# Kernel tuning notes

Hardware: AMD Instinct MI355X
Metric: run time of the kernel (lower is better)

The kernel has to match this reference:

```python
import math
import jax, jax.numpy as jnp
from jax import lax

D_MODEL = 2048
BATCH = 4
SEQ = 4096
DEPTH = 2

N_MIXERS = 4
GROUP_WIDTH = D_MODEL // N_MIXERS
N_HEADS_GLA = 4
N_HEADS_GDN = 4
N_POOL_GROUPS = 4
N_HEADS_FOX = 4
HEAD_DIM = GROUP_WIDTH // 4
GLA_KEY_DIM = HEAD_DIM // 2
GLA_GATE_RANK = 16
GLA_GATE_TAU = 16.0
GDN_CONV = 4
POOL_WINDOWS = (2, 4, 8, 16)
POOL_GROUP_DIM = GROUP_WIDTH // N_POOL_GROUPS
CHUNK = 64
FOX_BLOCK = 128
D_FF = 256 * int(math.ceil(8 * D_MODEL / 3 / 256))
FFN_CONV = 3
EPS = 1e-6

IN_SPLITS = (
    N_HEADS_GLA * GLA_KEY_DIM,
    N_HEADS_GLA * GLA_KEY_DIM,
    GROUP_WIDTH,
    GROUP_WIDTH,
    GLA_GATE_RANK,
    3 * GROUP_WIDTH,
    GROUP_WIDTH,
    N_HEADS_GDN,
    N_HEADS_GDN,
    GROUP_WIDTH,
    GROUP_WIDTH,
    GROUP_WIDTH,
    GROUP_WIDTH,
    N_HEADS_FOX,
)
IN_WIDTH = sum(IN_SPLITS)
SPLIT_IDX = tuple(sum(IN_SPLITS[:i + 1]) for i in range(len(IN_SPLITS) - 1))


def rmsnorm(x, w):
    xf = x.astype(jnp.float32)
    y = xf * lax.rsqrt(jnp.mean(xf * xf, axis=-1, keepdims=True) + EPS)
    return (y * w.astype(jnp.float32)).astype(x.dtype)


def l2norm(x):
    return x * lax.rsqrt(jnp.sum(x * x, axis=-1, keepdims=True) + EPS)


def causal_dwconv(x, w):
    width, T = w.shape[0], x.shape[1]
    xp = jnp.pad(x, ((0, 0), (width - 1, 0), (0, 0)))
    return sum(xp[:, j:j + T] * w[j] for j in range(width))


def gla_mixer(q, k, v, g_out, g_lr, w_lr, b_lr, norm_w):
    B, T, _ = q.shape
    H, dk, dv, C = N_HEADS_GLA, GLA_KEY_DIM, HEAD_DIM, CHUNK
    N = T // C
    logg = jax.nn.log_sigmoid(g_lr @ w_lr + b_lr) / GLA_GATE_TAU
    to_c = lambda t, d: jnp.transpose(t.reshape(B, N, C, H, d), (1, 0, 3, 2, 4))
    qc, kc, vc = to_c(q * dk ** -0.5, dk), to_c(k, dk), to_c(v, dv)
    bcum = jnp.cumsum(to_c(logg, dk), axis=3)
    causal = jnp.tril(jnp.ones((C, C), bool))[:, :, None]

    def step(S, inp):
        qi, ki, vi, bi = inp
        diff = bi[:, :, :, None, :] - bi[:, :, None, :, :]
        decay = jnp.exp(jnp.where(causal, diff, -jnp.inf))
        att = jnp.einsum('bhtd,bhsd,bhtsd->bhts', qi, ki, decay)
        o = jnp.einsum('bhts,bhsv->bhtv', att, vi) + jnp.einsum('bhtd,bhdv->bhtv', qi * jnp.exp(bi), S)
        blast = bi[:, :, -1:, :]
        S = S * jnp.exp(blast)[:, :, 0, :, None] + jnp.einsum('bhsd,bhsv->bhdv', ki * jnp.exp(blast - bi), vi)
        return S, o

    S0 = jnp.zeros((B, H, dk, dv), jnp.float32)
    _, o = lax.scan(step, S0, (qc, kc, vc, bcum))
    o = jnp.transpose(o, (1, 0, 3, 2, 4)).reshape(B, T, H, dv)
    o = rmsnorm(o, norm_w) * jax.nn.silu(g_out.reshape(B, T, H, dv))
    return o.reshape(B, T, H * dv)


def gated_deltanet_mixer(qkv, g_out, beta_in, a_in, conv_w, a_log, dt_bias, norm_w):
    B, T, _ = qkv.shape
    H, d, C = N_HEADS_GDN, HEAD_DIM, CHUNK
    N = T // C
    qkv = jax.nn.silu(causal_dwconv(qkv, conv_w))
    q, k, v = jnp.split(qkv, 3, axis=-1)
    q = l2norm(q.reshape(B, T, H, d)) * d ** -0.5
    k = l2norm(k.reshape(B, T, H, d))
    v = v.reshape(B, T, H, d)
    beta = jax.nn.sigmoid(beta_in)
    g = -jnp.exp(a_log) * jax.nn.softplus(a_in + dt_bias)
    to_c = lambda t: jnp.moveaxis(t.reshape(B, N, C, H, -1), 3, 1)
    qc, kc, vc = to_c(q), to_c(k), to_c(v)
    bc = to_c(beta[..., None])
    gcum = jnp.cumsum(to_c(g[..., None])[..., 0], axis=-1)
    incl = jnp.tril(jnp.ones((C, C), bool))
    strict = jnp.tril(jnp.ones((C, C), bool), -1)
    decay = jnp.exp(jnp.where(incl, gcum[..., :, None] - gcum[..., None, :], -jnp.inf))
    kbeta = kc * bc
    lmat = jnp.where(strict, jnp.einsum('bhnid,bhnjd->bhnij', kbeta, kc) * decay, 0.0)
    rhs = jnp.concatenate([vc * bc, kbeta * jnp.exp(gcum)[..., None]], axis=-1)
    sol = lax.linalg.triangular_solve(lmat + jnp.eye(C, dtype=lmat.dtype), rhs,
                                      left_side=True, lower=True, unit_diagonal=True)
    u, w = sol[..., :d], sol[..., d:]
    attn = jnp.einsum('bhnid,bhnjd->bhnij', qc, kc) * decay

    def step(S, inp):
        q_i, k_i, u_i, w_i, a_i, g_i = inp
        v_new = u_i - jnp.einsum('bhck,bhkv->bhcv', w_i, S)
        o = (jnp.einsum('bhck,bhkv->bhcv', q_i * jnp.exp(g_i)[..., None], S)
             + jnp.einsum('bhij,bhjv->bhiv', a_i, v_new))
        g_last = g_i[..., -1:]
        S = S * jnp.exp(g_last)[..., None] + jnp.einsum(
            'bhck,bhcv->bhkv', k_i * jnp.exp(g_last - g_i)[..., None], v_new)
        return S, o

    xs = tuple(jnp.moveaxis(t, 2, 0) for t in (qc, kc, u, w, attn, gcum))
    S0 = jnp.zeros((B, H, d, d), jnp.float32)
    _, o = lax.scan(step, S0, xs)
    o = jnp.moveaxis(jnp.moveaxis(o, 0, 2), 1, 3).reshape(B, T, H, d)
    o = rmsnorm(o, norm_w) * jax.nn.silu(g_out.reshape(B, T, H, d))
    return o.reshape(B, T, H * d)


def pool_mixer(u, w_grp, scale):
    B, T, Cw = u.shape
    cs = jnp.pad(jnp.cumsum(u, axis=1), ((0, 0), (1, 0), (0, 0)))
    pos = jnp.arange(1, T + 1, dtype=jnp.float32)
    outs = []
    for gi, win in enumerate(POOL_WINDOWS):
        sl = slice(gi * POOL_GROUP_DIM, (gi + 1) * POOL_GROUP_DIM)
        csg = cs[:, :, sl]
        lower = jnp.pad(csg[:, :T - win + 1], ((0, 0), (win - 1, 0), (0, 0)))
        mean = (csg[:, 1:] - lower) / jnp.minimum(pos, float(win))[None, :, None]
        outs.append(mean - u[:, :, sl])
    dlt = jnp.stack(outs, axis=2)
    y = jnp.einsum('btgc,gcd->btgd', dlt, w_grp).reshape(B, T, Cw)
    return y * scale


def forgetting_attention(q, k, v, f_in, f_bias):
    B, T, _ = q.shape
    H, d = N_HEADS_FOX, HEAD_DIM
    heads = lambda t: jnp.moveaxis(t.reshape(B, T, H, d), 2, 1)
    q, k, v = heads(q) * d ** -0.5, heads(k), heads(v)
    F = jnp.cumsum(jnp.moveaxis(jax.nn.log_sigmoid(f_in + f_bias), 2, 1), axis=-1)
    outs = []
    for i in range(T // FOX_BLOCK):
        s0, e = i * FOX_BLOCK, (i + 1) * FOX_BLOCK
        logits = (jnp.einsum('bhqd,bhkd->bhqk', q[:, :, s0:e], k[:, :, :e])
                  + F[:, :, s0:e, None] - F[:, :, None, :e])
        mask = jnp.arange(s0, e)[:, None] >= jnp.arange(e)[None, :]
        p = jax.nn.softmax(jnp.where(mask, logits, -jnp.inf), axis=-1)
        outs.append(jnp.einsum('bhqk,bhkd->bhqd', p, v[:, :, :e]))
    o = jnp.concatenate(outs, axis=2)
    return jnp.moveaxis(o, 1, 2).reshape(B, T, H * d)


def conv_ffn(h, w_gate, w_up, conv_w, conv_b, w_down):
    gate = causal_dwconv(h @ w_gate, conv_w) + conv_b
    return (jax.nn.silu(gate) * (h @ w_up)) @ w_down


def setup_inputs(seed: int = 0) -> dict:
    key = jax.random.key(seed)
    ks = iter(jax.random.split(key, 32))
    nrm = lambda shape, s: jax.random.normal(next(ks), shape, jnp.float32) * s
    L, D, F = DEPTH, D_MODEL, D_FF
    x = nrm((BATCH, SEQ, D), 1.0)
    c = nrm((BATCH, D), 1.0)
    w_mod = nrm((L, D, 6 * D), 0.5 * D ** -0.5)
    b_mod = nrm((L, 6 * D), 0.02)
    norm_mix = 1.0 + nrm((L, D), 0.1)
    norm_ffn = 1.0 + nrm((L, D), 0.1)
    w_in = nrm((L, D, IN_WIDTH), D ** -0.5)
    gla_w_lr = nrm((L, GLA_GATE_RANK, N_HEADS_GLA * GLA_KEY_DIM), GLA_GATE_RANK ** -0.5)
    gla_b_lr = nrm((L, N_HEADS_GLA * GLA_KEY_DIM), 0.1)
    gla_norm = 1.0 + nrm((L, HEAD_DIM), 0.1)
    gdn_conv = nrm((L, GDN_CONV, 3 * GROUP_WIDTH), GDN_CONV ** -0.5)
    gdn_a_log = jnp.log(jax.random.uniform(next(ks), (L, N_HEADS_GDN), jnp.float32, 1.0, 16.0))
    dt = jnp.exp(jax.random.uniform(next(ks), (L, N_HEADS_GDN), jnp.float32, math.log(1e-3), math.log(1e-1)))
    gdn_dt_bias = dt + jnp.log(-jnp.expm1(-dt))
    gdn_norm = 1.0 + nrm((L, HEAD_DIM), 0.1)
    pool_w = nrm((L, N_POOL_GROUPS, POOL_GROUP_DIM, POOL_GROUP_DIM), POOL_GROUP_DIM ** -0.5)
    pool_scale = 1.0 + nrm((L, GROUP_WIDTH), 0.1)
    fox_f_bias = 2.0 + nrm((L, N_HEADS_FOX), 0.5)
    w_out = nrm((L, D, D), D ** -0.5)
    ffn_w_gate = nrm((L, D, F), D ** -0.5)
    ffn_w_up = nrm((L, D, F), D ** -0.5)
    ffn_conv_w = nrm((L, FFN_CONV, F), FFN_CONV ** -0.5)
    ffn_conv_b = nrm((L, F), 0.02)
    ffn_w_down = nrm((L, F, D), F ** -0.5)
    norm_final = 1.0 + nrm((D,), 0.1)
    return {"x": x, "c": c, "w_mod": w_mod, "b_mod": b_mod, "norm_mix": norm_mix, "norm_ffn": norm_ffn,
            "w_in": w_in, "gla_w_lr": gla_w_lr, "gla_b_lr": gla_b_lr, "gla_norm": gla_norm,
            "gdn_conv": gdn_conv, "gdn_a_log": gdn_a_log, "gdn_dt_bias": gdn_dt_bias, "gdn_norm": gdn_norm,
            "pool_w": pool_w, "pool_scale": pool_scale, "fox_f_bias": fox_f_bias, "w_out": w_out,
            "ffn_w_gate": ffn_w_gate, "ffn_w_up": ffn_w_up, "ffn_conv_w": ffn_conv_w,
            "ffn_conv_b": ffn_conv_b, "ffn_w_down": ffn_w_down, "norm_final": norm_final}


def reference(x, c, w_mod, b_mod, norm_mix, norm_ffn, w_in, gla_w_lr, gla_b_lr, gla_norm,
              gdn_conv, gdn_a_log, gdn_dt_bias, gdn_norm, pool_w, pool_scale, fox_f_bias, w_out,
              ffn_w_gate, ffn_w_up, ffn_conv_w, ffn_conv_b, ffn_w_down, norm_final):
    B, T, D = x.shape
    f32 = lambda t: t.astype(jnp.float32)
    cond = jax.nn.silu(c)
    for l in range(DEPTH):
        mod = (cond @ w_mod[l] + b_mod[l]).reshape(B, 6, D)
        sh1, sc1, g1, sh2, sc2, g2 = [mod[:, i, None, :] for i in range(6)]

        h = rmsnorm(x, norm_mix[l]) * (1.0 + sc1) + sh1
        proj = f32(h @ w_in[l])
        (gla_q, gla_k, gla_v, gla_g, gla_lr, gdn_qkv, gdn_g, gdn_b, gdn_a,
         pool_u, fox_q, fox_k, fox_v, fox_f) = jnp.split(proj, SPLIT_IDX, axis=-1)
        y_a = gla_mixer(gla_q, gla_k, gla_v, gla_g, gla_lr, f32(gla_w_lr[l]), f32(gla_b_lr[l]), gla_norm[l])
        y_b = gated_deltanet_mixer(gdn_qkv, gdn_g, gdn_b, gdn_a, f32(gdn_conv[l]), f32(gdn_a_log[l]),
                                   f32(gdn_dt_bias[l]), gdn_norm[l])
        y_c = pool_mixer(pool_u, f32(pool_w[l]), f32(pool_scale[l]))
        y_d = forgetting_attention(fox_q, fox_k, fox_v, fox_f, f32(fox_f_bias[l]))
        y = jnp.concatenate([y_a, y_b, y_c, y_d], axis=-1).astype(x.dtype) @ w_out[l]
        x = x + g1 * y

        h = rmsnorm(x, norm_ffn[l]) * (1.0 + sc2) + sh2
        x = x + g2 * conv_ffn(h, ffn_w_gate[l], ffn_w_up[l], ffn_conv_w[l], ffn_conv_b[l], ffn_w_down[l])
    return rmsnorm(x, norm_final)
```

## Files before the change

kernel.hip:

```cpp
#include <hip/hip_runtime.h>
#include <hip/hip_cooperative_groups.h>
#include <cstdio>
#include <cstdint>
namespace cg = cooperative_groups;
#ifndef PG8_WGM
#define PG8_WGM 8
#endif
__device__ __forceinline__ int fresh_tid() { int t = threadIdx.x; asm volatile("" : "+v"(t)); return t; }
__device__ __forceinline__ int fresh_bid() { int t = blockIdx.x; asm volatile("" : "+s"(t)); return t; }
namespace pg8 {
#define PG8_LAS __attribute__((address_space(3)))
typedef unsigned short bf16_t;
typedef short bf16x8 __attribute__((ext_vector_type(8)));
typedef float f32x4 __attribute__((ext_vector_type(4)));
typedef unsigned u32x4 __attribute__((ext_vector_type(4)));
constexpr int BM = 256, BK = 64, HALF = 128, HTB = HALF * BK * 2  , STAGE_BYTES = 8 * HTB, NXCD = 8, WGM = PG8_WGM;

__host__ __device__ __forceinline__ int lds_byte(int r, int c) { const int st = (r >> 4) * 2 + (c >> 5), rr = r & 15, cc = c & 31, ob = rr * 64 + cc * 2; return st * 1024 + (ob ^ (((ob >> 9) & 1) << 5)); }
__host__ __device__ __forceinline__ void stage_rc(int b, int& R, int& C) { const int st = b / 1024, sb = b % 1024, swz = sb ^ (((sb >> 9) & 1) << 5); R = (st >> 1) * 16 + swz / 64; C = (st & 1) * 32 + (swz % 64) / 2; }
__host__ __device__ __forceinline__ int perm32(int rho) { const int n = rho >> 4, i = rho & 15; return 8 * (i >> 2) + 4 * n + (i & 3); }

struct Unit { int pm, pn; };
struct Gemm { const bf16_t* A; const bf16_t* Bt; int M, N, K; };

// ... 837 lines not shown
    bf16* Wt = QGt + 64 * PQ;
    bf16* K2Tt = Wt + 64 * PQ;
    bf16* ATTt = K2Tt + DK * 80;
    bf16* UTt = ATTt + 64 * 80;
    bf16* Gt = UTt + 128 * 80;
    float* DECt = (float*)(Gt + 64 * 136);
    float* PART = DECt + DK;
    float* RINV = PART + 512;
    f32x4 S[DK / 16];
#pragma unroll
    for (int kb = 0; kb < DK / 16; ++kb) S[kb] = (f32x4){0.f, 0.f, 0.f, 0.f};
    u32x4v rq[NQ], rw[NQ], rk[NQ], ra, ru[2]; float rdec = 0.f;
#define SCAN_ISSUE(n_) do { const unsigned char* it_ = scr_base + (size_t)(bh * 64 + (n_)) * item_bytes; \
        _Pragma("unroll") for (int i = 0; i < NQ; ++i) { rq[i] = *(const u32x4v*)(it_ + O_QG + (size_t)(tid + 512 * i) * 16); if (DELTA) rw[i] = *(const u32x4v*)(it_ + O_W + (size_t)(tid + 512 * i) * 16); \
            rk[i] = *(const u32x4v*)(it_ + O_K2T + (size_t)(tid + 512 * i) * 16); } \
        ra = *(const u32x4v*)(it_ + O_ATT + (size_t)tid * 16); \
        ru[0] = *(const u32x4v*)(it_ + O_UT + (size_t)tid * 16); ru[1] = *(const u32x4v*)(it_ + O_UT + (size_t)(tid + 512) * 16); \
        if (tid < DK) rdec = DELTA ? dec[bh * 64 + (n_)] : dec[(size_t)(bh * 64 + (n_)) * 64 + tid]; } while (0)
    SCAN_ISSUE(0);
    for (int n = 0; n < 64; ++n) {
        LDSBAR();
#pragma unroll
        for (int i = 0; i < NQ; ++i) { const int p = tid + 512 * i;
            { const int r = p / (DK / 8), cp = p % (DK / 8); lds_put_perm(QGt + r * PQ, 8 * cp, rq[i]); if (DELTA) lds_put_perm(Wt + r * PQ, 8 * cp, rw[i]); }
            { const int r = p >> 3, cp = p & 7; lds_put_perm(K2Tt + r * 80, 8 * cp, rk[i]); } }
        { const int r = tid >> 3, cp = tid & 7; lds_put_perm(ATTt + r * 80, 8 * cp, ra); }
#pragma unroll
        for (int i = 0; i < 2; ++i) { const int p = tid + 512 * i; const int r = p >> 3, cp = p & 7; *(u32x4v*)(UTt + r * 80 + 8 * cp) = ru[i]; }
        if (tid < DK) DECt[tid] = rdec;
        LDSBAR();
        if (n + 1 < 64) SCAN_ISSUE(n + 1);
        const size_t row0 = (size_t)b * T + n * 64;
        bf16x8 Sf[DK / 32];
#pragma unroll
        for (int ks = 0; ks < DK / 32; ++ks) Sf[ks] = pack8(S[2 * ks], S[2 * ks + 1]);
        f32x4 vn[4], o[4];
        bf16x8 f0[8], f1[8];
        u32x2v uu[4];
#pragma unroll
        for (int mt = 0; mt < 4; ++mt) { uu[mt] = *(const u32x2v*)(UTt + (16 * wave + fr) * 80 + 16 * mt + 4 * fq); o[mt] = (f32x4){0.f, 0.f, 0.f, 0.f}; }
        if (DELTA) {
            f32x4 P[4];
#pragma unroll
            for (int mt = 0; mt < 4; ++mt) P[mt] = (f32x4){0.f, 0.f, 0.f, 0.f};
#pragma unroll
            for (int q = 0; q < 8; ++q) f0[q] = afrag_lin(Wt + (16 * (q & 3) + fr) * PQ, 32 * (q >> 2), fq);
            SB();
#pragma unroll
            for (int q = 0; q < 8; ++q) f1[q] = afrag_lin(Wt + (16 * (q & 3) + fr) * PQ, 32 * (2 + (q >> 2)), fq);
            SB();
#pragma unroll
            for (int q = 0; q < 8; ++q) P[q & 3] = MFMA16(f0[q], Sf[q >> 2], P[q & 3]);
            SB();
#pragma unroll
            for (int q = 0; q < 8; ++q) f0[q] = afrag_lin(QGt + (16 * (q & 3) + fr) * PQ, 32 * (q >> 2), fq);
            SB();
#pragma unroll
            for (int q = 0; q < 8; ++q) P[q & 3] = MFMA16(f1[q], Sf[2 + (q >> 2)], P[q & 3]);
            SB();
#pragma unroll
            for (int q = 0; q < 8; ++q) f1[q] = afrag_lin(QGt + (16 * (q & 3) + fr) * PQ, 32 * (2 + (q >> 2)), fq);
            SB();
#pragma unroll
            for (int q = 0; q < 8; ++q) o[q & 3] = MFMA16(f0[q], Sf[q >> 2], o[q & 3]);
            SB();
#pragma unroll
            for (int q = 0; q < 8; ++q) f0[q] = afrag_lin(ATTt + (16 * (q & 3) + fr) * 80, 32 * (q >> 2), fq);
            SB();
#pragma unroll
            for (int q = 0; q < 8; ++q) o[q & 3] = MFMA16(f1[q], Sf[2 + (q >> 2)], o[q & 3]);
#pragma unroll
            for (int mt = 0; mt < 4; ++mt) vn[mt] = (f32x4){bflo(uu[mt].x), bfhi(uu[mt].x), bflo(uu[mt].y), bfhi(uu[mt].y)} - P[mt];
        } else {
#pragma unroll
            for (int q = 0; q < 8; ++q) f1[q] = afrag_lin(QGt + (16 * (q & 3) + fr) * PQ, 32 * (q >> 2), fq);
            SB();
#pragma unroll
            for (int q = 0; q < 8; ++q) f0[q] = afrag_lin(ATTt + (16 * (q & 3) + fr) * 80, 32 * (q >> 2), fq);
            SB();
#pragma unroll
            for (int q = 0; q < 8; ++q) o[q & 3] = MFMA16(f1[q], Sf[q >> 2], o[q & 3]);
#pragma unroll
            for (int mt = 0; mt < 4; ++mt) vn[mt] = (f32x4){bflo(uu[mt].x), bfhi(uu[mt].x), bflo(uu[mt].y), bfhi(uu[mt].y)};
        }
        bf16x8 Vf[2];
        Vf[0] = pack8(vn[0], vn[1]); Vf[1] = pack8(vn[2], vn[3]);
        SB();
        constexpr int NKB = DK / 16, KG = (NKB * 2) / 8;
#pragma unroll
        for (int q = 0; q < 8; ++q) { const int t = q, kb = t % NKB, k2 = t / NKB; f1[q] = afrag_lin(K2Tt + (16 * kb + fr) * 80, 32 * k2, fq); }
        SB();
#pragma unroll
        for (int q = 0; q < 8; ++q) o[q & 3] = MFMA16(f0[q], Vf[q >> 2], o[q & 3]);
#pragma unroll
        for (int kb = 0; kb < NKB; ++kb) S[kb] = S[kb] * *(const f32x4*)(DECt + 16 * kb + 4 * fq);
        SB();
        if (KG == 2) {
#pragma unroll
            for (int q = 0; q < 8; ++q) { const int t = 8 + q, kb = t % NKB, k2 = t / NKB; f0[q] = afrag_lin(K2Tt + (16 * kb + fr) * 80, 32 * k2, fq); }
            SB();
        }
#pragma unroll
        for (int q = 0; q < 8; ++q) { const int t = q, kb = t % NKB, k2 = t / NKB; S[kb] = MFMA16(f1[q], Vf[k2], S[kb]); }
        if (KG == 2) {
            SB();
#pragma unroll
            for (int q = 0; q < 8; ++q) { const int t = 8 + q, kb = t % NKB, k2 = t / NKB; S[kb] = MFMA16(f0[q], Vf[k2], S[kb]); }
        }
#pragma unroll
        for (int mt = 0; mt < 4; ++mt)
#pragma unroll
            for (int j = 0; j < 4; ++j) Y[(row0 + 16 * mt + 4 * fq + j) * D + ycol + 16 * wave + fr] = bf1(o[mt][j]);
    }
#undef SCAN_ISSUE
    __syncthreads();
}

__device__ __forceinline__ void phase_mixnorm(const bf16* PROJ, const float* gla_norm, const float* gdn_norm, bf16* Y) {
    const int tid_ = fresh_tid(), wave = __builtin_amdgcn_readfirstlane(tid_ >> 6), lane = tid_ & 63;
    const int gw = fresh_bid() * 8 + wave, NGW = gridDim.x * 8;
    const int hh = lane >> 3, c16 = (lane & 7) * 16;
    const float* nw = (hh < 4 ? gla_norm : gdn_norm) + c16;
    float nwv[16];
#pragma unroll
    for (int e = 0; e < 16; e += 4) *(f32x4*)(nwv + e) = *(const f32x4*)(nw + e);
    const int gcol = (hh < 4 ? C_GLA_G : C_GDN_G) + (hh & 3) * 128 + c16;
#define MIX_LOAD(m_, Y0, Y1, G0, G1) do { const bf16* yp_ = Y + (size_t)(m_) * D + 16 * lane; const bf16* gp_ = PROJ + (size_t)(m_) * INP + gcol; \
        Y0 = *(const u32x4v*)yp_; Y1 = *(const u32x4v*)(yp_ + 8); G0 = *(const u32x4v*)gp_; G1 = *(const u32x4v*)(gp_ + 8); } while (0)
#define MIX_DO(m_, y0, y1, g0, g1) do { \
        float o[16], g[16]; \
        o[0] = bflo(y0.x); o[1] = bfhi(y0.x); o[2] = bflo(y0.y); o[3] = bfhi(y0.y); o[4] = bflo(y0.z); o[5] = bfhi(y0.z); o[6] = bflo(y0.w); o[7] = bfhi(y0.w); \
        o[8] = bflo(y1.x); o[9] = bfhi(y1.x); o[10] = bflo(y1.y); o[11] = bfhi(y1.y); o[12] = bflo(y1.z); o[13] = bfhi(y1.z); o[14] = bflo(y1.w); o[15] = bfhi(y1.w); \
        g[0] = bflo(g0.x); g[1] = bfhi(g0.x); g[2] = bflo(g0.y); g[3] = bfhi(g0.y); g[4] = bflo(g0.z); g[5] = bfhi(g0.z); g[6] = bflo(g0.w); g[7] = bfhi(g0.w); \
        g[8] = bflo(g1.x); g[9] = bfhi(g1.x); g[10] = bflo(g1.y); g[11] = bfhi(g1.y); g[12] = bflo(g1.z); g[13] = bfhi(g1.z); g[14] = bflo(g1.w); g[15] = bfhi(g1.w); \
        float ss = 0.f; \
        _Pragma("unroll") for (int e = 0; e < 16; ++e) ss += o[e] * o[e]; \
        ss += DPPF(ss, 0xB1, 0xf, false); ss += DPPF(ss, 0x4E, 0xf, false); ss += DPPF(ss, 0x141, 0xf, false);     \
        const float rinv = rsqrtf(ss * (1.f / 128.f) + EPS); \
        float y[16]; \
        _Pragma("unroll") for (int e = 0; e < 16; ++e) y[e] = o[e] * rinv * nwv[e] * siluf_(g[e]); \
        bf16* yp = Y + (size_t)(m_) * D + 16 * lane; \
        u32x4v w; w.x = pk2(y[0], y[1]); w.y = pk2(y[2], y[3]); w.z = pk2(y[4], y[5]); w.w = pk2(y[6], y[7]); \
        *(u32x4v*)yp = w; \
        w.x = pk2(y[8], y[9]); w.y = pk2(y[10], y[11]); w.z = pk2(y[12], y[13]); w.w = pk2(y[14], y[15]); \
        *(u32x4v*)(yp + 8) = w; } while (0)
    if (gw >= M) return;
    u32x4v ay0, ay1, ag0, ag1, by0, by1, bg0, bg1;
    MIX_LOAD(gw, ay0, ay1, ag0, ag1);
    for (int m = gw; m < M; m += 2 * NGW) {
        const bool hb = m + NGW < M, ha = m + 2 * NGW < M;
        if (hb) MIX_LOAD(m + NGW, by0, by1, bg0, bg1);
        MIX_DO(m, ay0, ay1, ag0, ag1);
        if (ha) MIX_LOAD(m + 2 * NGW, ay0, ay1, ag0, ag1);
        if (hb) MIX_DO(m + NGW, by0, by1, bg0, bg1);
    }
#undef MIX_LOAD
#undef MIX_DO
}

__device__ __forceinline__ void fox_item(int idx, const bf16* PROJ, const bf16* VT, const float* FCUM, bf16* Y, unsigned char* lds) {
    const int tid = fresh_tid(), wave = __builtin_amdgcn_readfirstlane(tid >> 6), lane = tid & 63, fr = lane & 15, fq = lane >> 4;
    const int qb = 31 - (idx >> 4), bh = idx & 15, b = bh >> 2, h = bh & 3, q0 = qb * 128;
    constexpr int FOXBUF = 64 * 144 * 2 + 128 * 80 * 2 + 256;
    const int qrow = q0 + 16 * wave + fr;
    bf16x8 Qf[4];
    {
        const bf16* qp = PROJ + ((size_t)b * T + qrow) * INP + C_FOX_Q + h * 128 + 8 * fq;
        const float sc = 0.08838834764831845f * LOG2E;
#pragma unroll
        for (int ks = 0; ks < 4; ++ks) { const u32x4v v = *(const u32x4v*)(qp + 32 * ks); u32x4v w;
            w.x = pk2(bflo(v.x) * sc, bfhi(v.x) * sc); w.y = pk2(bflo(v.y) * sc, bfhi(v.y) * sc); w.z = pk2(bflo(v.z) * sc, bfhi(v.z) * sc); w.w = pk2(bflo(v.w) * sc, bfhi(v.w) * sc);
            Qf[ks] = __builtin_bit_cast(bf16x8, w); }
    }
    const float* Fb = FCUM + (size_t)bh * T;
    const float Fref = Fb[q0];
    const int ntile = (q0 + 128) / 64;
    f32x4 O[8];
#pragma unroll
    for (int dt = 0; dt < 8; ++dt) O[dt] = (f32x4){0.f, 0.f, 0.f, 0.f};
    float mrun = -INFINITY, lsum = 0.f;
    u32x4v rkA[2], rvA[2], rkB[2], rvB[2]; float rfA = 0.f, rfB = 0.f;
#define FOX_ISSUE(kt_, rk, rv, rf) do { const int k0_ = (kt_) * 64; \
        _Pragma("unroll") for (int i = 0; i < 2; ++i) { const int p_ = tid + 512 * i; \
            rk[i] = *(const u32x4v*)(PROJ + ((size_t)b * T + k0_ + (p_ >> 4)) * INP + C_FOX_K + h * 128 + 8 * (p_ & 15)); \
            rv[i] = *(const u32x4v*)(VT + ((size_t)bh * 128 + (p_ >> 3)) * T + k0_ + 8 * (p_ & 7)); } \
        if (tid < 64) rf = (Fref - Fb[k0_ + tid]) * LOG2E; } while (0)
#define FOX_PUT(buf_, rk, rv, rf) do { bf16* Kw_ = (bf16*)(lds + (buf_) * FOXBUF); bf16* Vw_ = Kw_ + 64 * 144; float* Fw_ = (float*)(Vw_ + 128 * 80); \
        _Pragma("unroll") for (int i = 0; i < 2; ++i) { const int p_ = tid + 512 * i; \
            *(u32x4v*)(Kw_ + (p_ >> 4) * 144 + 8 * (p_ & 15)) = rk[i]; lds_put_perm(Vw_ + (p_ >> 3) * 80, 8 * (p_ & 7), rv[i]); } \
        if (tid < 64) Fw_[tid] = rf; } while (0)
#define FOX_STEP(kt_, rk, rv, rf) do { \
        if ((kt_) + 1 < ntile) FOX_PUT(((kt_) + 1) & 1, rk, rv, rf); \
        if ((kt_) + 3 < ntile) FOX_ISSUE((kt_) + 3, rk, rv, rf); \
        const bf16* Kt = (const bf16*)(lds + ((kt_) & 1) * FOXBUF); const bf16* VTt = Kt + 64 * 144; const float* Ft = (const float*)(VTt + 128 * 80); \
        const int k0 = (kt_) * 64; \
        if (k0 <= q0 + 16 * wave + 15) { \
            f32x4 s[4]; bf16x8 fa[8], fb[8]; \
            _Pragma("unroll") for (int q = 0; q < 8; ++q) fa[q] = *(const bf16x8*)(Kt + (16 * (q & 3) + fr) * 144 + 32 * (q >> 2) + 8 * fq); \
            SB(); \
            _Pragma("unroll") for (int q = 0; q < 8; ++q) fb[q] = *(const bf16x8*)(Kt + (16 * (q & 3) + fr) * 144 + 32 * (2 + (q >> 2)) + 8 * fq); \
            _Pragma("unroll") for (int t4 = 0; t4 < 4; ++t4) s[t4] = *(const f32x4*)(Ft + 16 * t4 + 4 * fq); \
            SB(); \
            _Pragma("unroll") for (int q = 0; q < 8; ++q) s[q & 3] = MFMA16(fa[q], Qf[q >> 2], s[q & 3]); \
            SB(); \
            _Pragma("unroll") for (int q = 0; q < 8; ++q) fa[q] = afrag_lin(VTt + (16 * q + fr) * 80, 0, fq); \
            SB(); \
            _Pragma("unroll") for (int q = 0; q < 8; ++q) s[q & 3] = MFMA16(fb[q], Qf[2 + (q >> 2)], s[q & 3]); \
            SB(); \
            _Pragma("unroll") for (int q = 0; q < 8; ++q) fb[q] = afrag_lin(VTt + (16 * q + fr) * 80, 32, fq); \
            SB(); \
            if (k0 + 63 > q0 + 16 * wave) { \
                _Pragma("unroll") for (int t4 = 0; t4 < 4; ++t4) \
                    _Pragma("unroll") for (int j = 0; j < 4; ++j) if (k0 + 16 * t4 + 4 * fq + j > qrow) s[t4][j] = -INFINITY; \
            } \
            float mx = -INFINITY; \
            _Pragma("unroll") for (int t4 = 0; t4 < 4; ++t4) mx = fmaxf(fmaxf(mx, fmaxf(s[t4][0], s[t4][1])), fmaxf(s[t4][2], s[t4][3])); \
            mx = fmaxf(mx, __shfl_xor(mx, 16)); mx = fmaxf(mx, __shfl_xor(mx, 32)); \
            const float mnew = fmaxf(mrun, mx); \
            const float alpha = __builtin_amdgcn_exp2f(mrun - mnew); \
            mrun = mnew; \
            float ps = 0.f; \
            _Pragma("unroll") for (int t4 = 0; t4 < 4; ++t4) \
                _Pragma("unroll") for (int j = 0; j < 4; ++j) { const float p = __builtin_amdgcn_exp2f(s[t4][j] - mnew); s[t4][j] = p; ps += p; } \
            lsum = lsum * alpha + ps; \
            bf16x8 Pf[2]; \
            Pf[0] = pack8(s[0], s[1]); Pf[1] = pack8(s[2], s[3]); \
            _Pragma("unroll") for (int dt = 0; dt < 8; ++dt) O[dt] = O[dt] * alpha; \
            _Pragma("unroll") for (int dt = 0; dt < 8; ++dt) O[dt] = MFMA16(fa[dt], Pf[0], O[dt]); \
            _Pragma("unroll") for (int dt = 0; dt < 8; ++dt) O[dt] = MFMA16(fb[dt], Pf[1], O[dt]); \
        } \
        LDSBAR(); } while (0)
    FOX_ISSUE(0, rkA, rvA, rfA);
    FOX_ISSUE(1, rkB, rvB, rfB);
    FOX_PUT(0, rkA, rvA, rfA);
    if (2 < ntile) FOX_ISSUE(2, rkA, rvA, rfA);
    LDSBAR();
    for (int kt = 0; kt < ntile; kt += 2) {
        FOX_STEP(kt, rkB, rvB, rfB);
        FOX_STEP(kt + 1, rkA, rvA, rfA);
    }
#undef FOX_ISSUE
#undef FOX_STEP
#undef FOX_PUT
    lsum += __shfl_xor(lsum, 16); lsum += __shfl_xor(lsum, 32);
    const float inv = 1.f / lsum;
    bf16* yp = Y + ((size_t)b * T + qrow) * D + 1536 + h * 128 + 4 * fq;
#pragma unroll
    for (int dt = 0; dt < 8; ++dt) { const f32x4 o = O[dt] * inv; u32x2v w; w.x = pk2(o.x, o.y); w.y = pk2(o.z, o.w); *(u32x2v*)(yp + 16 * dt) = w; }
    __syncthreads();
}

__device__ __forceinline__ void phase_act(const bf16* GU, const float* cw, const float* cb, bf16* ACT) {
    const size_t gt = (size_t)fresh_bid() * 512 + fresh_tid(), GT = (size_t)gridDim.x * 512;
    constexpr int NCG = DFF / 8, RUN = 32;
    for (size_t idx = gt; idx < (size_t)NCG * (M / RUN); idx += GT) {
        const int cgp = (int)(idx % NCG), run = (int)(idx / NCG), r0 = run * RUN, c0 = cgp * 8;
        float w0[8], w1[8], w2[8], bb[8];
#pragma unroll
        for (int e = 0; e < 8; e += 4) { *(f32x4*)(w0 + e) = *(const f32x4*)(cw + c0 + e); *(f32x4*)(w1 + e) = *(const f32x4*)(cw + DFF + c0 + e);
            *(f32x4*)(w2 + e) = *(const f32x4*)(cw + 2 * DFF + c0 + e); *(f32x4*)(bb + e) = *(const f32x4*)(cb + c0 + e); }
        u32x4v g2 = {0u, 0u, 0u, 0u}, g1 = g2;
        if ((r0 % T) != 0) { g2 = *(const u32x4v*)(GU + (size_t)(r0 - 2) * (2 * DFF) + c0); g1 = *(const u32x4v*)(GU + (size_t)(r0 - 1) * (2 * DFF) + c0); }
#pragma unroll 4
        for (int r = r0; r < r0 + RUN; ++r) {
            const u32x4v g = *(const u32x4v*)(GU + (size_t)r * (2 * DFF) + c0), u = *(const u32x4v*)(GU + (size_t)r * (2 * DFF) + DFF + c0);
            u32x4v o;
#define ACT2(k, fld) { const float a0 = w0[2 * k] * bflo(g2.fld) + w1[2 * k] * bflo(g1.fld) + w2[2 * k] * bflo(g.fld) + bb[2 * k]; \
                       const float a1 = w0[2 * k + 1] * bfhi(g2.fld) + w1[2 * k + 1] * bfhi(g1.fld) + w2[2 * k + 1] * bfhi(g.fld) + bb[2 * k + 1]; \
                       o.fld = pk2(siluf_(a0) * bflo(u.fld), siluf_(a1) * bfhi(u.fld)); }
            ACT2(0, x) ACT2(1, y) ACT2(2, z) ACT2(3, w)
#undef ACT2
            *(u32x4v*)(ACT + (size_t)r * DFF + c0) = o;
            g2 = g1; g1 = g;
        }
    }
}

__device__ __forceinline__ void phase_actfix(const float* GLAST, const float* GFIRST, const float* UFIRST, const float* cw, const float* cb, bf16* ACTp) {
    const int gt = fresh_bid() * 512 + fresh_tid(), GT = gridDim.x * 512;
    constexpr int NCG = DFF / 8;
    for (int idx = gt; idx < NCG * 2 * (M / 256); idx += GT) {
        const int cgp = idx % NCG, ri = idx / NCG, i = ri & 1, pm = ri >> 1, c0 = cgp * 8;
        const bool first = (pm % (T / 256)) == 0;
        float g[8], u[8], g1[8], g2[8];
#pragma unroll
        for (int e = 0; e < 8; e += 4) {
            *(f32x4*)(g + e) = *(const f32x4*)(GFIRST + (size_t)(pm * 2 + i) * DFF + c0 + e);
            *(f32x4*)(u + e) = *(const f32x4*)(UFIRST + (size_t)(pm * 2 + i) * DFF + c0 + e);
            const f32x4 z = {0.f, 0.f, 0.f, 0.f};
            const f32x4 l1 = first ? z : *(const f32x4*)(GLAST + (size_t)((pm - 1) * 2 + 1) * DFF + c0 + e);
            const f32x4 l0 = first ? z : *(const f32x4*)(GLAST + (size_t)((pm - 1) * 2 + 0) * DFF + c0 + e);
            const f32x4 f0 = *(const f32x4*)(GFIRST + (size_t)(pm * 2 + 0) * DFF + c0 + e);
            *(f32x4*)(g1 + e) = (i == 1) ? f0 : l1;
            *(f32x4*)(g2 + e) = (i == 1) ? l1 : l0;
        }
        float o[8];
#pragma unroll
        for (int e = 0; e < 8; ++e) { const float a = cw[c0 + e] * g2[e] + cw[DFF + c0 + e] * g1[e] + cw[2 * DFF + c0 + e] * g[e] + cb[c0 + e]; o[e] = siluf_(a) * u[e]; }
        u32x4v w; w.x = pk2(o[0], o[1]); w.y = pk2(o[2], o[3]); w.z = pk2(o[4], o[5]); w.w = pk2(o[6], o[7]);
        *(u32x4v*)(ACTp + (size_t)(pm * 256 + i) * DFF + c0) = w;
    }
}

#ifndef GEMM_ALIGN
#define GEMM_ALIGN true
#endif
#ifndef GEMM_SP2
#define GEMM_SP2 true
#endif
#ifndef WGM_IN
#define WGM_IN 4
#endif
#ifndef WGM_OUT
#define WGM_OUT 4
#endif
#ifndef WGM_GU
#define WGM_GU 4
#endif
#ifndef WGM_DN
#define WGM_DN 4
#endif
#ifndef CREP
#define CREP 1
#endif
#ifndef CLO
#define CLO 0
#define CHI 0
#endif
#ifndef SREP
#define SREP 1
#endif
#ifndef FREP
#define FREP 1
#endif
struct Args { const float* in[24]; float* out; unsigned char* ws; };
enum { I_X = 0, I_C, I_WMOD, I_BMOD, I_NMIX, I_NFFN, I_WIN, I_GLAWLR, I_GLABLR, I_GLANORM, I_GDNCONV, I_GDNALOG, I_GDNDT, I_GDNNORM,
       I_POOLW, I_POOLSC, I_FOXB, I_WOUT, I_WGATE, I_WUP, I_FCW, I_FCB, I_WDOWN, I_NFINAL };

typedef const Args __attribute__((address_space(4)))* KArgsP;
__device__ __forceinline__ KArgsP fresh_args() { KArgsP p = (KArgsP)__builtin_amdgcn_kernarg_segment_ptr(); asm volatile("" : "+s"(p)); return p; }
#define KA fresh_args()
#define ws (KA->ws)
#define MOD ((float*)(ws + WS_MOD))
#define FCUM ((float*)(ws + WS_FCUM))
#define GLADEC ((float*)(ws + WS_GLADEC))
#define GDNDEC ((float*)(ws + WS_GDNDEC))
#define PWT ((bf16*)(ws + WS_PWT))
#define H ((bf16*)(ws + WS_H))
#define ACT ((bf16*)(ws + WS_ACT))
#define PROJ ((bf16*)(ws + WS_PROJ))
#define Y ((bf16*)(ws + WS_Y))
#define GU ((bf16*)(ws + WS_GU))
#define VT ((bf16*)(ws + WS_VT))
__global__ void __launch_bounds__(512, 2) mk_fwd(Args a) {
    extern __shared__ __attribute__((aligned(16))) unsigned char lds[];
#ifdef TEST_NOSYNC
    struct { __device__ void sync() const { __syncthreads(); } } grid;
#else
    cg::grid_group grid = cg::this_grid();
#endif
    const int G = gridDim.x;
#define bx fresh_bid()
    {
        volatile LAS unsigned* bst = (volatile LAS unsigned*)((LAS unsigned char*)lds + (LDS_BYTES - 64));
        if (threadIdx.x < 2) bst[threadIdx.x] = 0u;
        __syncthreads();
        (void)xcd_barrier_post((unsigned*)ws, bst);
    }
#define GSYNC() do { XcdBarrier b_; b_.bar = (unsigned*)ws; b_.x = xb_xcc_id(); b_.st = (volatile LAS unsigned*)((LAS unsigned char*)lds + (LDS_BYTES - 64)); xcd_barrier(b_); } while (0)
    PG8_LAS unsigned char* gl = (PG8_LAS unsigned char*)lds;

#ifndef NO_MOD
    phase_mod(KA->in[I_C], KA->in[I_WMOD], KA->in[I_BMOD], MOD, lds);
#endif
    if (KA->out == nullptr) grid.sync();
    GSYNC();
#ifdef TEST_NOLOOP
    for (int l = 0; l < 1; ++l) {
#else
#pragma unroll
    for (int l = 0; l < NL; ++l) {
#endif
        const float* modl = MOD + (size_t)l * NB * MODW;
        const float* xin = (l == 0) ? KA->in[I_X] : KA->out;
        {
            LayerW L{KA->in[I_WIN] + (size_t)l * D * INW, KA->in[I_WOUT] + (size_t)l * D * D, KA->in[I_WGATE] + (size_t)l * D * DFF, KA->in[I_WUP] + (size_t)l * D * DFF,
                     KA->in[I_WDOWN] + (size_t)l * DFF * D, KA->in[I_POOLW] + (size_t)l * 4 * 128 * 128};
#ifndef NO_TR
            phase_transpose(L, ws, lds, 0, 0, G);
#endif
            phase_norm(xin, KA->in[I_NMIX] + (size_t)l * D, modl, 0, 1, H);
        }
        GSYNC();
#ifdef DUP_A
        {
            LayerW L{KA->in[I_WIN] + (size_t)l * D * INW, KA->in[I_WOUT] + (size_t)l * D * D, KA->in[I_WGATE] + (size_t)l * D * DFF, KA->in[I_WUP] + (size_t)l * D * DFF,
                     KA->in[I_WDOWN] + (size_t)l * DFF * D, KA->in[I_POOLW] + (size_t)l * 4 * 128 * 128};
#ifndef NO_TR
            phase_transpose(L, ws, lds, 0, 0, G);
#endif
            phase_norm(xin, KA->in[I_NMIX] + (size_t)l * D, modl, 0, 1, H);
        }
        GSYNC();
#endif
        {
            pg8::Gemm g{H, (const bf16*)(ws + WS_WIN), M, INP, D}; pg8::StaticOrder S; S.init(M, INP, G, bx, WGM_IN);
            pg8::EpiStoreBf16 E{PROJ, INP};
#ifndef NO_GEMM0
            pg8::gemm_phase<pg8::EpiStoreBf16, pg8::StaticOrder, GEMM_ALIGN, GEMM_SP2>(gl, g, S, E);
#endif
        }
        GSYNC();
#ifdef DUP_B
        {
            pg8::Gemm g{H, (const bf16*)(ws + WS_WIN), M, INP, D}; pg8::StaticOrder S; S.init(M, INP, G, bx, WGM_IN);
            pg8::EpiStoreBf16 E{PROJ, INP};
#ifndef NO_GEMM0
            pg8::gemm_phase<pg8::EpiStoreBf16, pg8::StaticOrder, GEMM_ALIGN, GEMM_SP2>(gl, g, S, E);
#endif
        }
        GSYNC();
#endif
        {
            const float* conv_w = KA->in[I_GDNCONV] + (size_t)l * 4 * 1536;
            for (int rep_ = 0; rep_ < CREP; ++rep_)
            for (int it = bx; it < 4100; it += G) {
                if (rep_ > 0 && !(it >= CLO && it < CHI)) continue;
#ifndef NO_GDNP
                if (it < 1024) gdn_prep_item(it, PROJ, conv_w, KA->in[I_GDNALOG] + l * 4, KA->in[I_GDNDT] + l * 4, ws + WS_GDN, GDNDEC, lds);
                else
#endif
#ifndef NO_GLAP
                if (it < 2048) gla_prep_item(it - 1024, PROJ, KA->in[I_GLAWLR] + (size_t)l * 16 * 256, KA->in[I_GLABLR] + (size_t)l * 256, ws + WS_GLA, GLADEC, lds);
                else
#endif
#ifndef NO_POOL
                if (it < 3072) pool_item(it - 2048, PROJ, PWT, KA->in[I_POOLSC] + (size_t)l * 512, Y, lds);
                else
#endif
                if (it < 4096) vt_item(it - 3072, PROJ, VT, lds);
                else fcum_item(it - 4096, PROJ, KA->in[I_FOXB] + l * 4, FCUM, lds);
            }
        }
        GSYNC();
#ifdef DUP_C
        {
            const float* conv_w = KA->in[I_GDNCONV] + (size_t)l * 4 * 1536;
            for (int rep_ = 0; rep_ < CREP; ++rep_)
            for (int it = bx; it < 4100; it += G) {
                if (rep_ > 0 && !(it >= CLO && it < CHI)) continue;
#ifndef NO_GDNP
                if (it < 1024) gdn_prep_item(it, PROJ, conv_w, KA->in[I_GDNALOG] + l * 4, KA->in[I_GDNDT] + l * 4, ws + WS_GDN, GDNDEC, lds);
                else
#endif
#ifndef NO_GLAP
                if (it < 2048) gla_prep_item(it - 1024, PROJ, KA->in[I_GLAWLR] + (size_t)l * 16 * 256, KA->in[I_GLABLR] + (size_t)l * 256, ws + WS_GLA, GLADEC, lds);
                else
#endif
#ifndef NO_POOL
                if (it < 3072) pool_item(it - 2048, PROJ, PWT, KA->in[I_POOLSC] + (size_t)l * 512, Y, lds);
                else
#endif
                if (it < 4096) vt_item(it - 3072, PROJ, VT, lds);
                else fcum_item(it - 4096, PROJ, KA->in[I_FOXB] + l * 4, FCUM, lds);
            }
        }
        GSYNC();
#endif
        {
            for (int rep_ = 0; rep_ < SREP; ++rep_)
            for (int s = bx; s < 32; s += G) {
#ifndef NO_SCAN
                if (s < 16) scan_bh<128, true>(s, ws + WS_GDN, GDN_ITEM, GDNDEC, PROJ, C_GDN_G + (s & 3) * 128, KA->in[I_GDNNORM] + (size_t)l * 128, Y, 512 + (s & 3) * 128, lds);
                else scan_bh<64, false>(s - 16, ws + WS_GLA, GLA_ITEM, GLADEC, PROJ, C_GLA_G + (s & 3) * 128, KA->in[I_GLANORM] + (size_t)l * 128, Y, (s & 3) * 128, lds);
#endif
            }
            const int NA = (G > 32) ? G - 32 : G, ab = (G > 32) ? bx - 32 : bx;
            for (int rep_ = 0; rep_ < FREP; ++rep_)
            if (ab >= 0) for (int r = 0;; ++r) { const int idx = r * NA + ((r & 1) ? NA - 1 - ab : ab); if (r * NA >= 512) break;
#ifndef NO_FOX
 if (idx < 512) fox_item(idx, PROJ, VT, FCUM, Y, lds);
#endif
 }
            {
                LayerW L{KA->in[I_WIN] + (size_t)l * D * INW, KA->in[I_WOUT] + (size_t)l * D * D, KA->in[I_WGATE] + (size_t)l * D * DFF, KA->in[I_WUP] + (size_t)l * D * DFF,
                         KA->in[I_WDOWN] + (size_t)l * DFF * D, KA->in[I_POOLW] + (size_t)l * 4 * 128 * 128};
                if (G > 32) phase_transpose(L, ws, lds, 1, 32, G - 32); else phase_transpose(L, ws, lds, 1, 0, G);
            }
        }
        GSYNC();
#ifdef DUP_D
        {
            for (int rep_ = 0; rep_ < SREP; ++rep_)
            for (int s = bx; s < 32; s += G) {
#ifndef NO_SCAN
                if (s < 16) scan_bh<128, true>(s, ws + WS_GDN, GDN_ITEM, GDNDEC, PROJ, C_GDN_G + (s & 3) * 128, KA->in[I_GDNNORM] + (size_t)l * 128, Y, 512 + (s & 3) * 128, lds);
                else scan_bh<64, false>(s - 16, ws + WS_GLA, GLA_ITEM, GLADEC, PROJ, C_GLA_G + (s & 3) * 128, KA->in[I_GLANORM] + (size_t)l * 128, Y, (s & 3) * 128, lds);
#endif
            }
            const int NA = (G > 32) ? G - 32 : G, ab = (G > 32) ? bx - 32 : bx;
            for (int rep_ = 0; rep_ < FREP; ++rep_)
            if (ab >= 0) for (int r = 0;; ++r) { const int idx = r * NA + ((r & 1) ? NA - 1 - ab : ab); if (r * NA >= 512) break;
#ifndef NO_FOX
 if (idx < 512) fox_item(idx, PROJ, VT, FCUM, Y, lds);
#endif
 }
            {
                LayerW L{KA->in[I_WIN] + (size_t)l * D * INW, KA->in[I_WOUT] + (size_t)l * D * D, KA->in[I_WGATE] + (size_t)l * D * DFF, KA->in[I_WUP] + (size_t)l * D * DFF,
                         KA->in[I_WDOWN] + (size_t)l * DFF * D, KA->in[I_POOLW] + (size_t)l * 4 * 128 * 128};
                if (G > 32) phase_transpose(L, ws, lds, 1, 32, G - 32); else phase_transpose(L, ws, lds, 1, 0, G);
            }
        }
        GSYNC();
#endif
        phase_mixnorm(PROJ, KA->in[I_GLANORM] + (size_t)l * 128, KA->in[I_GDNNORM] + (size_t)l * 128, Y);
        GSYNC();
        {
            pg8::Gemm g{Y, (const bf16*)(ws + WS_WOUT), M, D, D}; pg8::StaticOrder S; S.init(M, D, G, bx, WGM_OUT);
            pg8::EpiResid E{xin, KA->out, modl + 2 * D, D, MODW, T};
#ifndef NO_GEMM1
            pg8::gemm_phase<pg8::EpiResid, pg8::StaticOrder, GEMM_ALIGN, GEMM_SP2>(gl, g, S, E);
#endif
        }
        GSYNC();
#ifdef DUP_E
        if (l == 0) {
        {
            pg8::Gemm g{Y, (const bf16*)(ws + WS_WOUT), M, D, D}; pg8::StaticOrder S; S.init(M, D, G, bx, WGM_OUT);
            pg8::EpiResid E{xin, KA->out, modl + 2 * D, D, MODW, T};
#ifndef NO_GEMM1
            pg8::gemm_phase<pg8::EpiResid, pg8::StaticOrder, GEMM_ALIGN, GEMM_SP2>(gl, g, S, E);
#endif
        }
        GSYNC();
        }
#endif
        phase_norm(KA->out, KA->in[I_NFFN] + (size_t)l * D, modl, 3, 4, H);
        GSYNC();
#ifdef DUP_F
        phase_norm(KA->out, KA->in[I_NFFN] + (size_t)l * D, modl, 3, 4, H);
        GSYNC();
#endif
        {
            pg8::Gemm g{H, (const bf16*)(ws + WS_WGU), M, 2 * DFF, D}; pg8::StaticOrder S; S.init(M, 2 * DFF, G, bx, WGM_GU);
            pg8::EpiGateUp E{ACT, KA->in[I_FCW] + (size_t)l * 3 * DFF, KA->in[I_FCB] + (size_t)l * DFF, (float*)(ws + WS_SIDE), (float*)(ws + WS_SIDE) + (size_t)128 * DFF, (float*)(ws + WS_SIDE) + (size_t)256 * DFF,
                              (PG8_LAS float*)(gl + 131072), DFF};
            pg8::gemm_phase<pg8::EpiGateUp, pg8::StaticOrder, GEMM_ALIGN, GEMM_SP2>(gl, g, S, E);
        }
        GSYNC();
        phase_actfix((const float*)(ws + WS_SIDE), (const float*)(ws + WS_SIDE) + (size_t)128 * DFF, (const float*)(ws + WS_SIDE) + (size_t)256 * DFF,
                     KA->in[I_FCW] + (size_t)l * 3 * DFF, KA->in[I_FCB] + (size_t)l * DFF, ACT);
        GSYNC();
        {
            pg8::Gemm g{ACT, (const bf16*)(ws + WS_WDN), M, D, DFF}; pg8::StaticOrder S; S.init(M, D, G, bx, WGM_DN);
            pg8::EpiResid E{KA->out, KA->out, modl + 5 * D, D, MODW, T};
#ifndef NO_GEMM3
            pg8::gemm_phase<pg8::EpiResid, pg8::StaticOrder, GEMM_ALIGN, GEMM_SP2>(gl, g, S, E);
#endif
        }
        GSYNC();
    }
#ifdef XSYNC
    for (int i_ = 0; i_ < XSYNC; ++i_) GSYNC();
#endif
    phase_final_norm(KA->out, KA->in[I_NFINAL]);
}

#undef KA
#undef ws
#undef MOD
#undef FCUM
#undef GLADEC
#undef GDNDEC
#undef PWT
#undef H
#undef ACT
#undef PROJ
#undef Y
#undef GU
#undef VT
#undef bx
extern "C" void kernel_launch(void* const* d_in, const int* in_sizes, int n_in, void* d_out, int out_size, void* d_ws, size_t ws_size, hipStream_t stream) {
    static int grid = 0;
    if (grid == 0) {
        int dev = 0, cus = 0, per_cu = 0;
        (void)hipGetDevice(&dev);
        (void)hipDeviceGetAttribute(&cus, hipDeviceAttributeMultiprocessorCount, dev);
        (void)hipFuncSetAttribute((const void*)mk_fwd, hipFuncAttributeMaxDynamicSharedMemorySize, LDS_BYTES);
        (void)hipOccupancyMaxActiveBlocksPerMultiprocessor(&per_cu, (const void*)mk_fwd, 512, LDS_BYTES);
        if (per_cu < 1) fprintf(stderr, "kernel_launch: occupancy query reports %d blocks per CU\n", per_cu);
        if (n_in != 24 || out_size != M * D || ws_size < WS_END) { fprintf(stderr, "kernel_launch: unexpected shapes (n_in %d out %d ws %zu)\n", n_in, out_size, ws_size); grid = -1; return; }
        grid = cus > 0 ? cus : 256;
    }
    if (grid < 0) return;
    if (hipMemsetAsync(d_ws, 0, 65536, stream) != hipSuccess) { fprintf(stderr, "kernel_launch: memset of the barrier words failed\n"); return; }
    Args a{};
    for (int i = 0; i < 24; ++i) a.in[i] = (const float*)d_in[i];
    a.out = (float*)d_out; a.ws = (unsigned char*)d_ws;
    void* args[] = {&a};
    hipError_t e = hipLaunchCooperativeKernel((const void*)mk_fwd, dim3(grid), dim3(512), args, LDS_BYTES, stream);
    if (e != hipSuccess) fprintf(stderr, "kernel_launch: cooperative launch failed: %s (grid %d)\n", hipGetErrorString(e), grid);
}
```

Baseline: 3.934 ms.

## Fuse ConvFFN activation fix into down-GEMM tiles and rebalance forgetting-attention items

When the grid is 256 workgroups, each workgroup now computes the conv/SiLU activation fix-up only for the row tiles it will consume in the down-projection GEMM. This replaces the grid-wide sync with a local wait and barrier. Separately, when 224 workgroups run the forgetting-attention phase, a static hand-tuned assignment pairs long and short causal query blocks per head so each workgroup gets balanced work. The risks are rows that other workgroups need but nobody has finished writing, and redundant fix-up computation when several workgroups share a row tile.

```diff
diff --git a/kernel.hip b/kernel.hip
--- a/kernel.hip
+++ b/kernel.hip
@@ -1163,6 +1163,32 @@
     }
 }
 
+__device__ __forceinline__ void actfix_tile(int pm, const float* GLAST, const float* GFIRST, const float* UFIRST, const float* cw, const float* cb, bf16* ACTp) {
+    const int tid = fresh_tid();
+    constexpr int NCG = DFF / 8;
+    const bool first = (pm % (T / 256)) == 0;
+    for (int idx = tid; idx < 2 * NCG; idx += 512) {
+        const int cgp = idx % NCG, i = idx / NCG, c0 = cgp * 8;
+        unsigned pk[4];
+#pragma unroll
+        for (int h2 = 0; h2 < 2; ++h2) {
+            const int c = c0 + 4 * h2;
+            const f32x4 z = {0.f, 0.f, 0.f, 0.f};
+            const f32x4 g = *(const f32x4*)(GFIRST + (size_t)(pm * 2 + i) * DFF + c), u = *(const f32x4*)(UFIRST + (size_t)(pm * 2 + i) * DFF + c);
+            const f32x4 l1 = first ? z : *(const f32x4*)(GLAST + (size_t)((pm - 1) * 2 + 1) * DFF + c);
+            const f32x4 l0 = first ? z : *(const f32x4*)(GLAST + (size_t)((pm - 1) * 2 + 0) * DFF + c);
+            const f32x4 f0 = *(const f32x4*)(GFIRST + (size_t)(pm * 2 + 0) * DFF + c);
+            const f32x4 g1 = (i == 1) ? f0 : l1, g2 = (i == 1) ? l1 : l0;
+            const f32x4 w0 = *(const f32x4*)(cw + c), w1 = *(const f32x4*)(cw + DFF + c), w2 = *(const f32x4*)(cw + 2 * DFF + c), bb = *(const f32x4*)(cb + c);
+            const f32x4 a = w0 * g2 + w1 * g1 + w2 * g + bb;
+            const f32x4 o = {siluf_(a.x) * u.x, siluf_(a.y) * u.y, siluf_(a.z) * u.z, siluf_(a.w) * u.w};
+            pk[2 * h2] = pk2(o.x, o.y); pk[2 * h2 + 1] = pk2(o.z, o.w);
+        }
+        u32x4v w; w.x = pk[0]; w.y = pk[1]; w.z = pk[2]; w.w = pk[3];
+        *(u32x4v*)(ACTp + (size_t)(pm * 256 + i) * DFF + c0) = w;
+    }
+}
+
 #ifndef GEMM_ALIGN
 #define GEMM_ALIGN true
 #endif
@@ -1338,6 +1364,14 @@
             }
             const int NA = (G > 32) ? G - 32 : G, ab = (G > 32) ? bx - 32 : bx;
             for (int rep_ = 0; rep_ < FREP; ++rep_)
+            if (ab >= 0 && NA == 224) {
+                const int fbh = ab & 15, slot = ab >> 4;
+                const int n_it = (slot < 13) ? 2 : 6;
+                for (int k = 0; k < n_it; ++k) {
+                    const int qbk = (slot < 13) ? ((k == 0) ? 31 - slot : 5 + slot) : ((k == 0) ? 18 : 5 - k);
+                    fox_item((31 - qbk) * 16 + fbh, PROJ, VT, FCUM, Y, lds);
+                }
+            } else
             if (ab >= 0) for (int r = 0;; ++r) { const int idx = r * NA + ((r & 1) ? NA - 1 - ab : ab); if (r * NA >= 512) break;
 #ifndef NO_FOX
  if (idx < 512) fox_item(idx, PROJ, VT, FCUM, Y, lds);
@@ -1361,6 +1395,14 @@
             }
             const int NA = (G > 32) ? G - 32 : G, ab = (G > 32) ? bx - 32 : bx;
             for (int rep_ = 0; rep_ < FREP; ++rep_)
+            if (ab >= 0 && NA == 224) {
+                const int fbh = ab & 15, slot = ab >> 4;
+                const int n_it = (slot < 13) ? 2 : 6;
+                for (int k = 0; k < n_it; ++k) {
+                    const int qbk = (slot < 13) ? ((k == 0) ? 31 - slot : 5 + slot) : ((k == 0) ? 18 : 5 - k);
+                    fox_item((31 - qbk) * 16 + fbh, PROJ, VT, FCUM, Y, lds);
+                }
+            } else
             if (ab >= 0) for (int r = 0;; ++r) { const int idx = r * NA + ((r & 1) ? NA - 1 - ab : ab); if (r * NA >= 512) break;
 #ifndef NO_FOX
  if (idx < 512) fox_item(idx, PROJ, VT, FCUM, Y, lds);
@@ -1409,9 +1451,22 @@
             pg8::gemm_phase<pg8::EpiGateUp, pg8::StaticOrder, GEMM_ALIGN, GEMM_SP2>(gl, g, S, E);
         }
         GSYNC();
-        phase_actfix((const float*)(ws + WS_SIDE), (const float*)(ws + WS_SIDE) + (size_t)128 * DFF, (const float*)(ws + WS_SIDE) + (size_t)256 * DFF,
-                     KA->in[I_FCW] + (size_t)l * 3 * DFF, KA->in[I_FCB] + (size_t)l * DFF, ACT);
-        GSYNC();
+        if (G == 256) {
+            const int c_ = bx;
+#pragma unroll
+            for (int i_ = 0; i_ < (M / 256) * (D / 256) / 256; ++i_) {
+                constexpr int nM_ = M / 256, nN_ = D / 256, nwg_ = nM_ * nN_, q_ = nwg_ / 8;
+                const int L_ = i_ * 256 + c_, wg_ = (L_ % 8) * q_ + L_ / 8;
+                const int nig_ = WGM_DN * nN_, fm_ = (wg_ / nig_) * WGM_DN, gsz_ = (nM_ - fm_) < WGM_DN ? (nM_ - fm_) : WGM_DN;
+                const int pm_ = fm_ + ((wg_ % nig_) % gsz_);
+                actfix_tile(pm_, (const float*)(ws + WS_SIDE), (const float*)(ws + WS_SIDE) + (size_t)128 * DFF, (const float*)(ws + WS_SIDE) + (size_t)256 * DFF,
+                            KA->in[I_FCW] + (size_t)l * 3 * DFF, KA->in[I_FCB] + (size_t)l * DFF, ACT); }
+            asm volatile("s_waitcnt vmcnt(0)" ::: "memory"); __syncthreads();
+        } else {
+            phase_actfix((const float*)(ws + WS_SIDE), (const float*)(ws + WS_SIDE) + (size_t)128 * DFF, (const float*)(ws + WS_SIDE) + (size_t)256 * DFF,
+                         KA->in[I_FCW] + (size_t)l * 3 * DFF, KA->in[I_FCB] + (size_t)l * DFF, ACT);
+            GSYNC();
+        }
         {
             pg8::Gemm g{ACT, (const bf16*)(ws + WS_WDN), M, D, DFF}; pg8::StaticOrder S; S.init(M, D, G, bx, WGM_DN);
             pg8::EpiResid E{KA->out, KA->out, modl + 5 * D, D, MODW, T};
```

Measured after the change: 3.936 ms (median of 2 runs). Within noise of the previous version (+0.0%).
